# Performance work log

Measured on AMD Instinct MI355X. Metric: run time of the kernel, lower is better.

Reference implementation:

```python
"""Two-layer hybrid decoder trunk (YOCO-style dual path).

Layer 0 (self-decoder half): pre-RMSNorm -> one combined projection producing
q | k | v | per-head forget logits | SiLU gate -> QK-norm -> causal forgetting
attention (FoX: softmax logits plus cumulative log forget-gate bias, no rotary),
swept in 128-query blocks -> output * silu(gate) -> output projection -> residual.

Shared K/V: RMSNorm of the residual stream after the last A layer, one K/V
projection (4 KV heads), key QK-norm and partial rotary, computed once.

Layer 1 (cross-decoder half): pre-RMSNorm -> one combined projection producing
q | SiLU gate -> QK-norm, partial rotary (first 16 of 64 dims, theta 5e5) ->
sliding-window (128) grouped-query attention over the shared K/V with learned
per-head attention sinks, in banded 128-blocks -> output * silu(gate) ->
output projection -> residual.

Inputs: x (BATCH, SEQ, D_MODEL) float32, positions (SEQ,) int32, plus weights.
Output: (BATCH, SEQ, D_MODEL).
"""
import jax, jax.numpy as jnp
from jax import lax

D_MODEL = 1024
BATCH = 8
SEQ = 2048
DEPTH = 2

HEAD_DIM = 64
N_HEADS_A = D_MODEL // HEAD_DIM
WIDTH_A = N_HEADS_A * HEAD_DIM
N_Q_HEADS_B = D_MODEL // HEAD_DIM
N_KV_HEADS_B = 4
WIDTH_B = N_Q_HEADS_B * HEAD_DIM
KV_WIDTH_B = N_KV_HEADS_B * HEAD_DIM
WINDOW = 128
Q_BLOCK = 128
ROT_DIM = HEAD_DIM // 4
ROPE_THETA = 500000.0
EPS = 1e-6
N_A_LAYERS = DEPTH // 2
N_B_LAYERS = DEPTH - N_A_LAYERS


def rmsnorm(x, g):
    xf = x.astype(jnp.float32)
    y = xf * lax.rsqrt(jnp.mean(xf * xf, axis=-1, keepdims=True) + EPS)
    return (y * g.astype(jnp.float32)).astype(x.dtype)


def partial_rope(x, positions):
    x_rot, x_pass = x[..., :ROT_DIM], x[..., ROT_DIM:]
    half = ROT_DIM // 2
    inv_freq = jnp.power(jnp.float32(ROPE_THETA), -jnp.arange(0, ROT_DIM, 2, dtype=jnp.float32) / ROT_DIM)
    ang = positions.astype(jnp.float32)[:, None] * inv_freq[None, :]
    cos = jnp.cos(ang)[None, :, None, :]
    sin = jnp.sin(ang)[None, :, None, :]
    xr = x_rot.astype(jnp.float32)
    x1, x2 = xr[..., :half], xr[..., half:]
    rot = jnp.concatenate([x1 * cos - x2 * sin, x1 * sin + x2 * cos], axis=-1)
    return jnp.concatenate([rot.astype(x.dtype), x_pass], axis=-1)


def fox_attention(q, k, v, log_f):
    b, s, h, d = q.shape
    nb = s // Q_BLOCK
    scale = HEAD_DIM ** -0.5
    c = jnp.cumsum(log_f, axis=1)
    c_k = jnp.transpose(c, (0, 2, 1))
    q_blocks = jnp.moveaxis(q.reshape(b, nb, Q_BLOCK, h, d), 1, 0)
    c_blocks = jnp.moveaxis(c_k.reshape(b, h, nb, Q_BLOCK), 2, 0)
    k_pos = jnp.arange(s)

    def block(args):
        idx, qi, ci = args
        logits = jnp.einsum('bqhd,bkhd->bhqk', qi, k, preferred_element_type=jnp.float32) * scale
        logits = logits + ci[..., :, None] - c_k[..., None, :]
        q_pos = idx * Q_BLOCK + jnp.arange(Q_BLOCK)
        causal = k_pos[None, :] <= q_pos[:, None]
        logits = jnp.where(causal, logits, -jnp.inf)
        p = jax.nn.softmax(logits, axis=-1)
        return jnp.einsum('bhqk,bkhd->bqhd', p.astype(v.dtype), v)

    out = lax.map(block, (jnp.arange(nb), q_blocks, c_blocks))
    return jnp.moveaxis(out, 0, 1).reshape(b, s, h, d)


def swa_sink_attention(q, k, v, sinks):
    b, s, hq, d = q.shape
    hkv = k.shape[2]
    g = hq // hkv
    nb = s // WINDOW
    scale = HEAD_DIM ** -0.5
    qb = q.reshape(b, nb, WINDOW, hkv, g, d)
    pad = ((0, 0), (WINDOW, 0), (0, 0), (0, 0))
    kb = jnp.pad(k, pad).reshape(b, nb + 1, WINDOW, hkv, d)
    vb = jnp.pad(v, pad).reshape(b, nb + 1, WINDOW, hkv, d)
    k_band = jnp.concatenate([kb[:, :-1], kb[:, 1:]], axis=2)
    v_band = jnp.concatenate([vb[:, :-1], vb[:, 1:]], axis=2)
    logits = jnp.einsum('bnqhgd,bnkhd->bnhgqk', qb, k_band, preferred_element_type=jnp.float32) * scale
    diff = (jnp.arange(WINDOW)[:, None] + WINDOW) - jnp.arange(2 * WINDOW)[None, :]
    in_window = (diff >= 0) & (diff < WINDOW)
    k_abs = jnp.arange(nb)[:, None] * WINDOW + jnp.arange(2 * WINDOW)[None, :] - WINDOW
    valid = in_window[None] & (k_abs >= 0)[:, None, :]
    logits = jnp.where(valid[None, :, None, None], logits, -jnp.inf)
    sink = jnp.broadcast_to(sinks.astype(jnp.float32).reshape(1, 1, hkv, g, 1, 1), logits.shape[:-1] + (1,))
    probs = jax.nn.softmax(jnp.concatenate([logits, sink], axis=-1), axis=-1)[..., :-1]
    out = jnp.einsum('bnhgqk,bnkhd->bnqhgd', probs.astype(v.dtype), v_band)
    return out.reshape(b, s, hq, d)


def setup_inputs(seed: int = 0) -> dict:
    key = jax.random.key(seed)
    ks = jax.random.split(key, 20)
    f32 = jnp.float32
    in_a = 3 * WIDTH_A + N_HEADS_A + WIDTH_A
    in_b = WIDTH_B + WIDTH_B
    return {
        "x": jax.random.normal(ks[0], (BATCH, SEQ, D_MODEL), f32),
        "positions": jnp.arange(SEQ, dtype=jnp.int32),
        "norm_a_g": 1.0 + 0.02 * jax.random.normal(ks[1], (N_A_LAYERS, D_MODEL), f32),
        "w_in_a": jax.random.normal(ks[2], (N_A_LAYERS, D_MODEL, in_a), f32) * D_MODEL ** -0.5,
        "b_forget": 3.0 + 0.1 * jax.random.normal(ks[3], (N_A_LAYERS, N_HEADS_A), f32),
        "qnorm_a_g": 1.0 + 0.02 * jax.random.normal(ks[4], (N_A_LAYERS, HEAD_DIM), f32),
        "knorm_a_g": 1.0 + 0.02 * jax.random.normal(ks[5], (N_A_LAYERS, HEAD_DIM), f32),
        "w_out_a": jax.random.normal(ks[6], (N_A_LAYERS, WIDTH_A, D_MODEL), f32) * WIDTH_A ** -0.5,
        "kv_norm_g": 1.0 + 0.02 * jax.random.normal(ks[7], (D_MODEL,), f32),
        "w_kv": jax.random.normal(ks[8], (D_MODEL, 2 * KV_WIDTH_B), f32) * D_MODEL ** -0.5,
        "knorm_b_g": 1.0 + 0.02 * jax.random.normal(ks[9], (HEAD_DIM,), f32),
        "norm_b_g": 1.0 + 0.02 * jax.random.normal(ks[10], (N_B_LAYERS, D_MODEL), f32),
        "w_in_b": jax.random.normal(ks[11], (N_B_LAYERS, D_MODEL, in_b), f32) * D_MODEL ** -0.5,
        "qnorm_b_g": 1.0 + 0.02 * jax.random.normal(ks[12], (N_B_LAYERS, HEAD_DIM), f32),
        "sinks": 0.5 * jax.random.normal(ks[13], (N_B_LAYERS, N_Q_HEADS_B), f32),
        "w_out_b": jax.random.normal(ks[14], (N_B_LAYERS, WIDTH_B, D_MODEL), f32) * WIDTH_B ** -0.5,
    }


def reference(x, positions, norm_a_g, w_in_a, b_forget, qnorm_a_g, knorm_a_g, w_out_a,
              kv_norm_g, w_kv, knorm_b_g, norm_b_g, w_in_b, qnorm_b_g, sinks, w_out_b):
    b, s, _ = x.shape
    h = x
    k_shared = None
    v_shared = None
    for layer in range(DEPTH):
        if layer < N_A_LAYERS:
            i = layer
            u = rmsnorm(h, norm_a_g[i])
            proj = u @ w_in_a[i]
            q, k, v, f_logit, gate = jnp.split(
                proj, [WIDTH_A, 2 * WIDTH_A, 3 * WIDTH_A, 3 * WIDTH_A + N_HEADS_A], axis=-1)
            q = rmsnorm(q.reshape(b, s, N_HEADS_A, HEAD_DIM), qnorm_a_g[i])
            k = rmsnorm(k.reshape(b, s, N_HEADS_A, HEAD_DIM), knorm_a_g[i])
            v = v.reshape(b, s, N_HEADS_A, HEAD_DIM)
            log_f = jax.nn.log_sigmoid((f_logit + b_forget[i]).astype(jnp.float32))
            o = fox_attention(q, k, v, log_f).reshape(b, s, WIDTH_A)
            h = h + (o * jax.nn.silu(gate)) @ w_out_a[i]
        else:
            if layer == N_A_LAYERS:
                u_kv = rmsnorm(h, kv_norm_g)
                k_s, v_s = jnp.split(u_kv @ w_kv, [KV_WIDTH_B], axis=-1)
                k_shared = partial_rope(rmsnorm(k_s.reshape(b, s, N_KV_HEADS_B, HEAD_DIM), knorm_b_g), positions)
                v_shared = v_s.reshape(b, s, N_KV_HEADS_B, HEAD_DIM)
            j = layer - N_A_LAYERS
            u = rmsnorm(h, norm_b_g[j])
            q, gate = jnp.split(u @ w_in_b[j], [WIDTH_B], axis=-1)
            q = partial_rope(rmsnorm(q.reshape(b, s, N_Q_HEADS_B, HEAD_DIM), qnorm_b_g[j]), positions)
            o = swa_sink_attention(q, k_shared, v_shared, sinks[j]).reshape(b, s, WIDTH_B)
            h = h + (o * jax.nn.silu(gate)) @ w_out_b[j]
    return h
```

## Files before the change

kernel.hip:

```cpp
#define MK_CUTS 0
#define NAIVE_MASK 0
#include <hip/hip_runtime.h>
#include <stdint.h>
#include <cstdio>
#include <cmath>

typedef unsigned short bf16_t;
typedef short bf16x8 __attribute__((ext_vector_type(8)));
typedef float f32x4 __attribute__((ext_vector_type(4)));

constexpr int BATCH = 8, SEQ = 2048, DM = 1024, NH = 16, HD = 64, M = BATCH * SEQ;
constexpr int KVW = 256;
constexpr int NA = 4096;
constexpr int NB = 2560;
constexpr int WINA = 4112;
constexpr float EPS = 1e-6f;
constexpr float LOG2E = 1.4426950408889634f;
constexpr float C2 = 0.125f * LOG2E;

constexpr size_t MiB = 1u << 20;
constexpr size_t WS_CTL = 0;
constexpr size_t WS_WTA = 2 * MiB;
constexpr size_t WS_WTOA = 10 * MiB;
constexpr size_t WS_WTB = 12 * MiB;
// ... 272 lines not shown
    __device__ __forceinline__ void a_ready(const Unit&) const {}
    __device__ __forceinline__ void done(const Unit&) const {}
};


typedef float f32x2_t __attribute__((ext_vector_type(2))); typedef __bf16 bf16x2_t __attribute__((ext_vector_type(2)));
__device__ __forceinline__ unsigned cvtpk(float lo, float hi) { f32x2_t v = {lo, hi}; bf16x2_t b = __builtin_convertvector(v, bf16x2_t); return __builtin_bit_cast(unsigned, b); }
__device__ __forceinline__ float silu1(float v) { return v * __builtin_amdgcn_rcpf(1.0f + __builtin_amdgcn_exp2f(-1.4426950408889634f * v)); }
constexpr float EPI_EPS = 1e-6f, EPI_C2 = 0.125f * 1.4426950408889634f;

template <int LAYER> struct EpiProj {
    static constexpr bool PERM = true, AFTER_DRAIN = false;
    const float* rs;
    const float* gq; const float* gk; const float* rope;
    bf16_t* base;
    PG8_LAS float* xch;
    __device__ __forceinline__ void operator()(f32x4 (&acc)[2][2][4][2], const Unit& u, int wr, int wc, int fr, int fq) const {
        int kind, tcol, pitch; size_t doff;
        constexpr size_t Mi = (size_t)1 << 20;
        if (LAYER == 0) { kind = u.pn >> 2; tcol = (u.pn & 3) * 256; pitch = 1024; doff = (size_t)kind * (16 * Mi); }
        else { if (u.pn == 0) { kind = 1; tcol = 0; pitch = 256; doff = 32 * Mi; } else if (u.pn == 1) { kind = 2; tcol = 0; pitch = 256; doff = 36 * Mi; }
               else if (u.pn < 6) { kind = 0; tcol = (u.pn - 2) * 256; pitch = 1024; doff = 0; } else { kind = 3; tcol = (u.pn - 6) * 256; pitch = 1024; doff = 16 * Mi; } }
        bf16_t* dst = base + doff;
        const int rowl0 = wr * 64 + fr, row0 = u.pm * BM + rowl0;
#pragma unroll
        for (int ai = 0; ai < 2; ++ai)
#pragma unroll
            for (int m = 0; m < 4; ++m) { const int r = row0 + ai * HALF + m * 16; float rsv;
                if (LAYER == 0) rsv = rs[r]; else { const f32x4 pp = *(const f32x4*)(rs + (size_t)r * 4); rsv = 1.0f / sqrtf(((pp[0] + pp[1]) + (pp[2] + pp[3])) * (1.0f / 1024.0f) + EPI_EPS); }
#pragma unroll
                for (int bj = 0; bj < 2; ++bj) { acc[ai][bj][m][0] *= rsv; acc[ai][bj][m][1] *= rsv; } }
        bf16_t* dcol = dst + tcol + wc * 32 + 8 * fq;
        if (kind <= 1) {
#pragma unroll
            for (int ai = 0; ai < 2; ++ai)
#pragma unroll
                for (int m = 0; m < 4; ++m)
#pragma unroll
                    for (int bj = 0; bj < 2; ++bj) { const f32x4 a = acc[ai][bj][m][0], b = acc[ai][bj][m][1];
                        float ss = ((a[0] * a[0] + a[1] * a[1]) + (a[2] * a[2] + a[3] * a[3])) + ((b[0] * b[0] + b[1] * b[1]) + (b[2] * b[2] + b[3] * b[3]));
                        ss += __shfl_xor(ss, 16); ss += __shfl_xor(ss, 32);
                        if (fq == 0) xch[((ai * HALF + rowl0 + m * 16) * 2 + bj) * 4 + wc] = ss; }
            asm volatile("s_waitcnt lgkmcnt(0)" ::: "memory"); __builtin_amdgcn_s_barrier(); asm volatile("" ::: "memory");
            const float* g = kind == 0 ? gq : gk; const float sc = kind == 0 ? EPI_C2 : 1.0f;
            const int d0 = 32 * (wc & 1) + 8 * fq;
            const f32x4 g0 = *(const f32x4*)(g + d0) * sc, g1 = *(const f32x4*)(g + d0 + 4) * sc;
            const bool rot = LAYER == 1 && (wc & 1) == 0;
#pragma unroll
            for (int ai = 0; ai < 2; ++ai)
#pragma unroll
                for (int m = 0; m < 4; ++m) { const int r = row0 + ai * HALF + m * 16;
                    f32x4 cs0 = {}, cs1 = {}, sn0 = {}, sn1 = {};
                    if (rot) { const float* rp = rope + (size_t)(r & 2047) * 8; cs0 = *(const f32x4*)rp; cs1 = *(const f32x4*)(rp + 4); sn0 = *(const f32x4*)(rp + 16384); sn1 = *(const f32x4*)(rp + 16384 + 4); }
#pragma unroll
                    for (int bj = 0; bj < 2; ++bj) { const f32x2_t pr = *(const PG8_LAS f32x2_t*)(xch + ((ai * HALF + rowl0 + m * 16) * 2 + bj) * 4 + (wc & 2)); const float tot = pr[0] + pr[1];
                        const float hr = 1.0f / sqrtf(tot * (1.0f / 64.0f) + EPI_EPS);
                        f32x4 y0 = acc[ai][bj][m][0] * hr * g0, y1 = acc[ai][bj][m][1] * hr * g1;
                        if (rot) { f32x4 p0, p1;
#pragma unroll
                            for (int i = 0; i < 4; ++i) { p0[i] = __shfl_xor(y0[i], 16); p1[i] = __shfl_xor(y1[i], 16); }
                            if (fq == 0) { y0 = y0 * cs0 - p0 * sn0; y1 = y1 * cs1 - p1 * sn1; }
                            else if (fq == 1) { y0 = p0 * sn0 + y0 * cs0; y1 = p1 * sn1 + y1 * cs1; } }
                        u32x4 w; w.x = cvtpk(y0[0], y0[1]); w.y = cvtpk(y0[2], y0[3]); w.z = cvtpk(y1[0], y1[1]); w.w = cvtpk(y1[2], y1[3]);
                        *(u32x4*)(dcol + (size_t)r * pitch + bj * HALF) = w; }
                    asm volatile("" ::: "memory"); }
        } else {
#pragma unroll
            for (int ai = 0; ai < 2; ++ai)
#pragma unroll
                for (int m = 0; m < 4; ++m) { const int r = row0 + ai * HALF + m * 16;
#pragma unroll
                    for (int bj = 0; bj < 2; ++bj) { f32x4 y0 = acc[ai][bj][m][0], y1 = acc[ai][bj][m][1];
                        if (kind == 3) {
#pragma unroll
                            for (int i = 0; i < 4; ++i) { y0[i] = silu1(y0[i]); y1[i] = silu1(y1[i]); } }
                        u32x4 w; w.x = cvtpk(y0[0], y0[1]); w.y = cvtpk(y0[2], y0[3]); w.z = cvtpk(y1[0], y1[1]); w.w = cvtpk(y1[2], y1[3]);
                        *(u32x4*)(dcol + (size_t)r * pitch + bj * HALF) = w; } }
        }
    }
};

struct EpiRes1 {
    static constexpr bool PERM = false, AFTER_DRAIN = true;
    const float* x; float* out; bf16_t* hb; float* ss1;
    __device__ __forceinline__ void fused(f32x4 (&acc)[2][2][4][2], const Unit& u, int wr, int wc, int fr, int fq, PG8_LAS unsigned char* lds, int wid, int lane) const {
        PG8_LAS float* Pp = (PG8_LAS float*)lds;
        const int col0 = u.pn * BM + wc * 32 + 4 * fq;
#pragma unroll
        for (int ai = 0; ai < 2; ++ai)
#pragma unroll
            for (int m = 0; m < 4; ++m) { const int rl = ai * HALF + wr * 64 + m * 16 + fr; const size_t off = (size_t)(u.pm * BM + rl) * 1024 + col0; float ss = 0.f;
#pragma unroll
                for (int bj = 0; bj < 2; ++bj)
#pragma unroll
                    for (int n = 0; n < 2; ++n) { const f32x4 h = *(const f32x4*)(x + off + bj * HALF + n * 16) + acc[ai][bj][m][n];
                        *(f32x4*)(out + off + bj * HALF + n * 16) = h; ss += (h[0] * h[0] + h[1] * h[1]) + (h[2] * h[2] + h[3] * h[3]);
                        unsigned w0 = cvtpk(h[0], h[1]), w1 = cvtpk(h[2], h[3]); *(unsigned long long*)(hb + off + bj * HALF + n * 16) = (unsigned long long)w0 | ((unsigned long long)w1 << 32); }
                ss += __shfl_xor(ss, 16); ss += __shfl_xor(ss, 32);
                if (fq == 0) Pp[rl * 4 + wc] = ss;
                if (m & 1) asm volatile("" ::: "memory"); }
        asm volatile("s_waitcnt lgkmcnt(0)" ::: "memory"); __builtin_amdgcn_s_barrier(); asm volatile("" ::: "memory");
        const int t = wid * 64 + lane;
        if (t < 256) { const f32x4 pp = *(const PG8_LAS f32x4*)(Pp + t * 4); ss1[(size_t)(u.pm * BM + t) * 4 + u.pn] = (pp[0] + pp[1]) + (pp[2] + pp[3]); }
    }
};
struct EpiRes2 {
    static constexpr bool PERM = false, AFTER_DRAIN = true;
    float* out;
    __device__ __forceinline__ void fused(f32x4 (&acc)[2][2][4][2], const Unit& u, int wr, int wc, int fr, int fq, PG8_LAS unsigned char* lds, int wid, int lane) const {
        const int col0 = u.pn * BM + wc * 32 + 4 * fq;
#pragma unroll
        for (int ai = 0; ai < 2; ++ai)
#pragma unroll
            for (int m = 0; m < 4; ++m) { const size_t off = (size_t)(u.pm * BM + ai * HALF + wr * 64 + m * 16 + fr) * 1024 + col0;
#pragma unroll
                for (int bj = 0; bj < 2; ++bj)
#pragma unroll
                    for (int n = 0; n < 2; ++n) { float* o = out + off + bj * HALF + n * 16; *(f32x4*)o = *(const f32x4*)o + acc[ai][bj][m][n]; }
                if (m & 1) asm volatile("" ::: "memory"); }
    }
};

template <class Epi, class Sched, bool ALIGN_EPI = false, bool SP2 = false>
__device__ __forceinline__ void gemm_phase(PG8_LAS unsigned char* lds, const Gemm g, const Sched& S, const Epi& E) {
    int tid_ = threadIdx.x; asm volatile("" : "+v"(tid_));
    const int tid = tid_, wid = __builtin_amdgcn_readfirstlane(tid >> 6), lane = tid & 63, wr = wid >> 2, wc = wid & 3, fr = lane & 15, fq = lane >> 4;
    const int K = g.K, nt = K / BK;
    unsigned voffA[2], voffB[2];
#pragma unroll
    for (int i = 0; i < 2; ++i) { int R, C; stage_rc(tid * 16 + i * 8192, R, C); const int Rb = Epi::PERM ? ((R & ~31) + perm32(R & 31)) : R;
        voffA[i] = (unsigned)(R * K + C) * 2u; voffB[i] = (unsigned)(Rb * K + C) * 2u; }
    const size_t kstep = (size_t)(BK * 2);
    const size_t hstep = (size_t)HALF * K * 2;
    const size_t tstep = 2 * hstep;
    const unsigned ldsw = (unsigned)wid * 1024u;
    const int aoff = lds_byte(wr * 64 + fr, fq * 8), boff = lds_byte(wc * 32 + fr, fq * 8);
#define PG8_SA(b, h) (((b) * 2 + (h)) * HTB)
#define PG8_SB(b, h) ((4 + (b) * 2 + (h)) * HTB)
#define PG8_STAGE(bufoff, gbase, voff) do { _Pragma("unroll") for (int _i = 0; _i < 2; ++_i) \
        __builtin_amdgcn_global_load_lds((const unsigned*)((const char*)(gbase) + (voff)[_i]), (PG8_LAS unsigned*)(lds + (bufoff) + ldsw + _i * 8192), 16, 0, 0); } while (0)
#define PG8_LDA(dst, b, h) do { _Pragma("unroll") for (int m = 0; m < 4; ++m) _Pragma("unroll") for (int k = 0; k < 2; ++k) dst[m][k] = *(const PG8_LAS bf16x8*)(lds + PG8_SA(b, h) + aoff + m * 2048 + k * 1024); } while (0)
#define PG8_LDB(dst, b, h) do { _Pragma("unroll") for (int n = 0; n < 2; ++n) _Pragma("unroll") for (int k = 0; k < 2; ++k) dst[n][k] = *(const PG8_LAS bf16x8*)(lds + PG8_SB(b, h) + boff + n * 2048 + k * 1024); } while (0)
#define PG8_MMA(ai, bj, At, Bt) do { __builtin_amdgcn_s_setprio(1); _Pragma("unroll") for (int m = 0; m < 4; ++m) _Pragma("unroll") for (int n = 0; n < 2; ++n) _Pragma("unroll") for (int k = 0; k < 2; ++k) \
        acc[ai][bj][m][n] = __builtin_amdgcn_mfma_f32_16x16x32_bf16(Bt[n][k], At[m][k], acc[ai][bj][m][n], 0, 0, 0); __builtin_amdgcn_s_setprio(0); } while (0)
#define PG8_WAIT_V(n) asm volatile("s_waitcnt vmcnt(" #n ")" ::: "memory")
#define PG8_WAIT_L(n) asm volatile("s_waitcnt lgkmcnt(" #n ")" ::: "memory")
#define PG8_BAR __builtin_amdgcn_s_barrier()
#define PG8_SCHED __builtin_amdgcn_sched_barrier(0)
    Unit cur, nxt; int ui = 0;
    if (!S.next(0, cur)) return;
    f32x4 acc[2][2][4][2];
#pragma unroll
    for (int a = 0; a < 2; ++a)
#pragma unroll
        for (int b = 0; b < 2; ++b)
#pragma unroll
            for (int m = 0; m < 4; ++m)
#pragma unroll
                for (int n = 0; n < 2; ++n) acc[a][b][m][n] = (f32x4){0.f, 0.f, 0.f, 0.f};
    bf16x8 At[4][2], B0[2][2], B1[2][2];
    const char* cA = (const char*)g.A + (size_t)cur.pm * tstep; const char* cB = (const char*)g.Bt + (size_t)cur.pn * tstep;
    S.a_ready(cur);
    if constexpr (SP2) {
        PG8_STAGE(PG8_SB(0, 0), cB, voffB); PG8_STAGE(PG8_SB(0, 1), cB + hstep, voffB); PG8_STAGE(PG8_SA(0, 0), cA, voffA); PG8_STAGE(PG8_SA(0, 1), cA + hstep, voffA);
        if (wr == 1) PG8_BAR;
        PG8_WAIT_V(2); PG8_BAR;
        PG8_STAGE(PG8_SB(1, 0), cB + kstep, voffB); PG8_STAGE(PG8_SA(1, 0), cA + kstep, voffA); PG8_STAGE(PG8_SB(1, 1), cB + hstep + kstep, voffB);
        PG8_WAIT_V(6); PG8_BAR;
    } else {
        PG8_STAGE(PG8_SB(0, 0), cB, voffB); PG8_STAGE(PG8_SA(0, 0), cA, voffA); PG8_STAGE(PG8_SB(0, 1), cB + hstep, voffB); PG8_STAGE(PG8_SA(0, 1), cA + hstep, voffA);
        if (wr == 1) PG8_BAR;
        PG8_WAIT_V(4); PG8_BAR;
        PG8_STAGE(PG8_SB(1, 0), cB + kstep, voffB); PG8_STAGE(PG8_SA(1, 0), cA + kstep, voffA); PG8_STAGE(PG8_SB(1, 1), cB + hstep + kstep, voffB);
        PG8_WAIT_V(6); PG8_BAR;
    }
    for (;;) {
        const bool has_next = S.next(ui + 1, nxt);
        const char* nA = has_next ? (const char*)g.A + (size_t)nxt.pm * tstep : cA; const char* nB = has_next ? (const char*)g.Bt + (size_t)nxt.pn * tstep : cB;
        for (int t = 0; t < nt; t += 2) {
            const bool last = (t == nt - 2);
            const char* a1 = cA + (size_t)(t + 1) * kstep;
            const char* a2 = last ? nA : cA + (size_t)(t + 2) * kstep; const char* b2 = last ? nB : cB + (size_t)(t + 2) * kstep;
            const char* a3 = a2 + kstep; const char* b3 = b2 + kstep;
            if (last && has_next) S.a_ready(nxt);
            if constexpr (SP2) {
            PG8_LDB(B0, 0, 0); PG8_LDB(B1, 0, 1); PG8_SCHED; PG8_LDA(At, 0, 0); PG8_STAGE(PG8_SA(1, 1), a1 + hstep, voffA);
// ... 297 lines not shown
constexpr int RING_OFF = 0, RING_BYTES = 131072;
constexpr int LDSCTL_OFF = RING_BYTES, MISC_OFF = LDSCTL_OFF + 320;
constexpr int XCH_OFF = RING_BYTES + 1024;
constexpr int LDS_BYTES = 147456;
static_assert(XCH_OFF + 8192 <= LDS_BYTES && MISC_OFF + 128 <= XCH_OFF, "LDS map");

#define GAS __attribute__((address_space(1)))
#define LAS __attribute__((address_space(3)))
typedef unsigned v4u __attribute__((ext_vector_type(4)));
typedef GAS unsigned gu32;
#define RLX_AGENT __ATOMIC_RELAXED, __HIP_MEMORY_SCOPE_AGENT
#define LDS_WAIT() asm volatile("s_waitcnt lgkmcnt(0)" ::: "memory")
#define VM_WAIT() asm volatile("s_waitcnt vmcnt(0)" ::: "memory")
__device__ __forceinline__ unsigned pk2(float lo, float hi) { return f2bf(lo) | (f2bf(hi) << 16); }

#define XB_TMO      128
#define XB_XCNT(j)  (256  + 64 * (j))
#define XB_XSUB(j)  (1280 + 64 * (j))
#define XB_XGEN(j)  (2304 + 64 * (j))
#define XB_TOP      3328
#define XB_TOPGEN   3392
#define XCD_BAR_WORDS 3456
#define XB_SPIN_CAP (1u << 18)

__device__ __forceinline__ unsigned xb_ld(unsigned* p)              { return __hip_atomic_load(p, __ATOMIC_RELAXED, __HIP_MEMORY_SCOPE_AGENT); }
__device__ __forceinline__ unsigned xb_add(unsigned* p, unsigned v) { return __hip_atomic_fetch_add(p, v, __ATOMIC_RELAXED, __HIP_MEMORY_SCOPE_AGENT); }
__device__ __forceinline__ unsigned xb_xcc_id() { return (unsigned)__builtin_amdgcn_s_getreg((3 << 11) | 20) & 0xFu; }
#define XB_SPIN(cond, bar) do { unsigned _sp = 0; while (cond) { __builtin_amdgcn_s_sleep(1); \
    if ((++_sp & 255u) == 0u) { if (xb_ld(&(bar)[XB_TMO])) break; if (_sp > XB_SPIN_CAP) { atomicAdd(&(bar)[XB_TMO], 1u); break; } } } } while (0)

struct XcdBarrier {
    unsigned* bar; unsigned x;
    volatile LAS unsigned* st;
};

__device__ __forceinline__ XcdBarrier xcd_barrier_post(unsigned* bar, volatile LAS unsigned* st) {
    XcdBarrier b; b.bar = bar; b.x = xb_xcc_id(); b.st = st;
    if (threadIdx.x == 0) (void)xb_add(&bar[XB_XCNT(b.x)], 1u);
    return b;
}
__device__ __forceinline__ void xcd_barrier_complete(unsigned* bar, unsigned x, unsigned& nloc, unsigned& nx) {
    const unsigned G = gridDim.x * gridDim.y * gridDim.z;
    unsigned sum, cnt, mine, sp = 0u;
    for (;;) {
        sum = 0u; cnt = 0u; mine = 0u;
#pragma unroll
        for (unsigned j = 0; j < 16; ++j) { const unsigned c = xb_ld(&bar[XB_XCNT(j)]); sum += c; cnt += (c > 0u) ? 1u : 0u; mine = (j == x) ? c : mine; }
        if (sum == G) break;
        __builtin_amdgcn_s_sleep(1);
        if ((++sp & 255u) == 0u) { if (xb_ld(&bar[XB_TMO])) break; if (sp > XB_SPIN_CAP) { atomicAdd(&bar[XB_TMO], 1u); break; } }
    }
    nloc = mine > 0u ? mine : 1u; nx = cnt > 0u ? cnt : 1u;
}

__device__ __forceinline__ void xcd_barrier(const XcdBarrier& b) {
    asm volatile("s_waitcnt vmcnt(0)" ::: "memory");
    __syncthreads();
    if (threadIdx.x == 0) {
        unsigned* bar = b.bar;
        __builtin_amdgcn_s_waitcnt(0);
        unsigned nloc = b.st[0], nx = b.st[1];
        if (nloc == 0u) { xcd_barrier_complete(bar, b.x, nloc, nx); b.st[0] = nloc; b.st[1] = nx; }
        const unsigned old = xb_add(&bar[XB_XSUB(b.x)], 1u);
        const unsigned gen = old / nloc;
        if (old + 1u == (gen + 1u) * nloc) {
            __builtin_amdgcn_fence(__ATOMIC_RELEASE, "agent");
            asm volatile("s_waitcnt vmcnt(0)" ::: "memory");
            const unsigned og = xb_add(&bar[XB_TOP], 1u);
            const unsigned tg = og / nx;
            if (og + 1u == (tg + 1u) * nx) xb_add(&bar[XB_TOPGEN], 1u);
            else XB_SPIN(xb_ld(&bar[XB_TOPGEN]) == tg, bar);
            __builtin_amdgcn_fence(__ATOMIC_ACQUIRE, "agent");
            xb_add(&bar[XB_XGEN(b.x)], 1u);
            asm volatile("s_waitcnt vmcnt(0)" ::: "memory");
        } else {
            XB_SPIN(xb_ld(&bar[XB_XGEN(b.x)]) == gen, bar);
            __builtin_amdgcn_fence(__ATOMIC_ACQUIRE, "agent");
            asm volatile("s_waitcnt vmcnt(0)" ::: "memory");
        }
    }
    __syncthreads();
}

struct Frame {
    LAS unsigned char* lds;
    volatile LAS unsigned* MISC;
    gu32* ctl;
    int tid, lane, wave;
    int vcu, G;
};

__device__ __forceinline__ void p0_transpose_item(const float* W, int ldw, int col0, const float* gain, bf16_t* WT, LAS float* scr, int k0, int lane) {
    float w[32];
#pragma unroll
    for (int i = 0; i < 32; ++i) w[i] = W[(size_t)(k0 + 2 * i + (lane >> 5)) * ldw + col0 + (lane & 31)];
    const int c = lane & 7;
    f32x4 g0 = {1.f, 1.f, 1.f, 1.f}, g1 = g0;
    if (gain) { g0 = *(const f32x4*)(gain + k0 + 8 * c); g1 = *(const f32x4*)(gain + k0 + 8 * c + 4); }
#pragma unroll
    for (int i = 0; i < 32; ++i) { const int kk = 2 * i + (lane >> 5); scr[kk * 32 + ((lane & 31) ^ (((kk >> 3) & 7) << 2))] = w[i]; }
    LDS_WAIT(); asm volatile("" ::: "memory");
#pragma unroll
    for (int j = 0; j < 4; ++j) { const int n = (lane >> 3) + 8 * j; const LAS float* s = scr + (8 * c) * 32 + (n ^ (c << 2));
        v4u o; o.x = pk2(s[0 * 32] * g0[0], s[1 * 32] * g0[1]); o.y = pk2(s[2 * 32] * g0[2], s[3 * 32] * g0[3]); o.z = pk2(s[4 * 32] * g1[0], s[5 * 32] * g1[1]); o.w = pk2(s[6 * 32] * g1[2], s[7 * 32] * g1[3]);
        *(GAS v4u*)(WT + (size_t)n * 1024 + k0 + 8 * c) = o; }
    LDS_WAIT(); asm volatile("" ::: "memory");
}
__device__ __forceinline__ void p0_rows4(Frame& F, const P& p, int m0, const LAS float* WFl) {
    bf16_t* XB = (bf16_t*)(p.ws + WS_XB); float* RS0 = (float*)(p.ws + WS_RS0); float* LF = (float*)(p.ws + WS_LF);
    const int lane = F.lane;
    f32x4 v[4][4]; float rstd[4];
#pragma unroll
    for (int r = 0; r < 4; ++r) { const f32x4* xr = (const f32x4*)(p.x + (size_t)(m0 + r) * 1024) + lane; float ss = 0.f;
#pragma unroll
        for (int j = 0; j < 4; ++j) { v[r][j] = xr[64 * j]; ss += (v[r][j][0] * v[r][j][0] + v[r][j][1] * v[r][j][1]) + (v[r][j][2] * v[r][j][2] + v[r][j][3] * v[r][j][3]); }
        ss = wave_sum(ss); rstd[r] = 1.0f / sqrtf(ss * (1.0f / 1024.0f) + EPS); }
#pragma unroll
    for (int r = 0; r < 4; ++r)
#pragma unroll
        for (int j = 0; j < 4; ++j) { uint2 o; o.x = pk2(v[r][j][0], v[r][j][1]); o.y = pk2(v[r][j][2], v[r][j][3]); *(uint2*)(XB + (size_t)(m0 + r) * 1024 + 4 * (lane + 64 * j)) = o; }
    float a[64];
#pragma unroll
    for (int i = 0; i < 64; ++i) a[i] = 0.f;
#pragma unroll
    for (int h = 0; h < 16; ++h)
#pragma unroll
        for (int j = 0; j < 4; ++j) { const f32x4 w = *(const LAS f32x4*)(WFl + h * 1024 + 4 * (lane + 64 * j));
#pragma unroll
            for (int r = 0; r < 4; ++r) a[r * 16 + h] += (v[r][j][0] * w[0] + v[r][j][1] * w[1]) + (v[r][j][2] * w[2] + v[r][j][3] * w[3]);
            if (j == 3) asm volatile("" ::: "memory"); }
#define TR_STEP(OFF) { const bool up = (lane & OFF) != 0; _Pragma("unroll") for (int i = 0; i < OFF; ++i) { const float keep = up ? a[i + OFF] : a[i]; const float send = up ? a[i] : a[i + OFF]; a[i] = keep + __shfl_xor(send, OFF); } }
    TR_STEP(32) TR_STEP(16) TR_STEP(8) TR_STEP(4) TR_STEP(2) TR_STEP(1)
#undef TR_STEP
    const int rsel = lane >> 4, h = lane & 15;
    const float rsd = rsel == 0 ? rstd[0] : rsel == 1 ? rstd[1] : rsel == 2 ? rstd[2] : rstd[3];
    const float z = a[0] * rsd + p.b_forget[h];
    const float lf = fminf(z, 0.f) - log1pf(expf(-fabsf(z)));
    const int row = m0 + rsel, b = row / SEQ, s = row % SEQ;
    LF[((size_t)b * 16 + h) * SEQ + s] = lf;
    if (lane < 4) RS0[m0 + lane] = lane == 0 ? rstd[0] : lane == 1 ? rstd[1] : lane == 2 ? rstd[2] : rstd[3];
}
__device__ __forceinline__ void p0_prologue(Frame& F, const P& p) {
    bf16_t* WTA = (bf16_t*)(p.ws + WS_WTA); bf16_t* WTOA = (bf16_t*)(p.ws + WS_WTOA); bf16_t* WTB = (bf16_t*)(p.ws + WS_WTB); bf16_t* WTOB = (bf16_t*)(p.ws + WS_WTOB);
    LAS float* scr = (LAS float*)(F.lds + RING_OFF + F.wave * 8192);
    LAS float* WFl = (LAS float*)(F.lds + RING_OFF + 65536);
    const int gw = F.vcu * NWAVES + F.wave, NGW = F.G * NWAVES;
    { float wv[32], gv[32];
#pragma unroll
      for (int i = 0; i < 32; ++i) { const int e = F.tid + i * (NWAVES * 64), k = e >> 4, h = e & 15; wv[i] = p.w_in_a[(size_t)k * WINA + 3072 + h]; gv[i] = p.norm_a_g[k]; }
#pragma unroll
      for (int i = 0; i < 32; ++i) { const int e = F.tid + i * (NWAVES * 64), k = e >> 4, h = e & 15; WFl[h * 1024 + k] = gv[i] * wv[i]; } }
    __syncthreads();
    for (int rg = gw; rg < M / 4; rg += NGW) p0_rows4(F, p, rg * 4, WFl);
    constexpr int I_A = 16 * 128, I_OA = 16 * 32, I_KV = 16 * 16, I_B = 16 * 64, I_OB = 16 * 32, NITEMS = I_A + I_OA + I_KV + I_B + I_OB;
    for (int it = gw; it < NITEMS; it += NGW) {
        int r = it;
        if (r < I_A) { const int kb = r / 128, n0 = 32 * (r % 128); p0_transpose_item(p.w_in_a, WINA, n0 + (n0 >= 3072 ? 16 : 0), p.norm_a_g, WTA + (size_t)n0 * 1024, scr, 64 * kb, F.lane); continue; } r -= I_A;
        if (r < I_OA) { const int kb = r / 32, n0 = 32 * (r % 32); p0_transpose_item(p.w_out_a, 1024, n0, nullptr, WTOA + (size_t)n0 * 1024, scr, 64 * kb, F.lane); continue; } r -= I_OA;
        if (r < I_KV) { const int kb = r / 16, n0 = 32 * (r % 16); p0_transpose_item(p.w_kv, 512, n0, p.kv_norm_g, WTB + (size_t)n0 * 1024, scr, 64 * kb, F.lane); continue; } r -= I_KV;
        if (r < I_B) { const int kb = r / 64, n0 = 32 * (r % 64); p0_transpose_item(p.w_in_b, 2048, n0, p.norm_b_g, WTB + (size_t)(512 + n0) * 1024, scr, 64 * kb, F.lane); continue; } r -= I_B;
        { const int kb = r / 32, n0 = 32 * (r % 32); p0_transpose_item(p.w_out_b, 1024, n0, nullptr, WTOB + (size_t)n0 * 1024, scr, 64 * kb, F.lane); }
    }
    { const int gt = (F.G - 1 - F.vcu) * (NWAVES * 64) + F.tid;
      if (gt < 2048 * 8) { float* ROPE = (float*)(p.ws + WS_ROPE); const int s = gt >> 3, f = gt & 7; double sn, cs; sincos_d((double)p.positions[s] * p.invf[f], sn, cs); ROPE[gt] = (float)cs; ROPE[2048 * 8 + gt] = (float)sn; } }
    __syncthreads();
}
// ... 4 lines not shown
        const int bh = job >> 1, half = job & 1;
        const f32x4 v = *(const f32x4*)(LF + (size_t)bh * SEQ + F.tid * 4);
        const double l0 = (double)v[0], l1 = l0 + (double)v[1], l2 = l1 + (double)v[2], l3 = l2 + (double)v[3]; double incl = l3;
#pragma unroll
        for (int o = 1; o < 64; o <<= 1) { const double t = __shfl_up(incl, o); if (F.lane >= o) incl += t; }
        if (F.lane == 63) wsum[F.wave] = incl;
        __syncthreads();
        double base = 0.0;
#pragma unroll
        for (int w = 0; w < NWAVES; ++w) { const double t = wsum[w]; if (w < F.wave) base += t; }
        const double excl = base + incl - l3, L2E = 1.4426950408889634;
        if ((F.tid >> 8) == half) *(f32x4*)(CK2 + (size_t)bh * SEQ + F.tid * 4) = (f32x4){(float)((excl + l0) * L2E), (float)((excl + l1) * L2E), (float)((excl + l2) * L2E), (float)((excl + l3) * L2E)};
        __syncthreads();
    }
}
template <int MODE> __device__ __forceinline__ attn_body::AUnit attn_unit_of(int pv, int i) {
    attn_body::AUnit u;
    if (MODE == 0) { const int bh = pv >> 1, s = pv & 1, qb = (i == 0) ? s : (i == 1) ? 3 - s : (i == 2) ? 4 + s : 7 - s;
        u.b = bh >> 4; u.kvh = bh & 15; u.hq = bh & 15; u.q0 = 256 * qb; u.T0 = 0; }
    else { const int j = pv & 7, kvh = (pv >> 3) & 3, b = pv >> 5, qb = 2 * j + (i >> 1), hp = i & 1;
        u.b = b; u.kvh = kvh; u.hq = kvh * 4 + hp * 2; u.q0 = 128 * qb; u.T0 = qb > 0 ? 2 * qb - 2 : 0; }
    return u;
}
template <int MODE> __device__ __forceinline__ void attn_phase(Frame& F, const P& p, char* lds, bool dry) {
    typedef attn_body::bf16 abf;
    abf* Q = (abf*)(p.ws + (MODE ? WS_K0 : WS_Q0)); const abf* K = (const abf*)(p.ws + (MODE ? WS_G0 : WS_K0)); const abf* V = (const abf*)(p.ws + (MODE ? WS_G0 + 8 * MiB : WS_V0)); const abf* G = (const abf*)(p.ws + (MODE ? WS_V0 : WS_G0));
    abf* O = dry ? (abf*)(p.ws + WS_DUMMY) : Q;
    const float* ckb = (const float*)(p.ws + WS_CK2);
    attn_body::bf16x8 qr[4];
    const int n_units = F.vcu < 256 ? 4 * ((255 - F.vcu) / F.G + 1) : 0;
#pragma unroll 1
    for (int k = 0; k < n_units; ++k) {
        const int pv = F.vcu + (k >> 2) * F.G, pvn = F.vcu + ((k + 1) >> 2) * F.G;
        const attn_body::AUnit u = attn_unit_of<MODE>(pv, k & 3), un = attn_unit_of<MODE>(pvn, (k + 1) & 3);
        attn_body::attn_unit<MODE>(u, un, k > 0, k + 1 < n_units, qr, Q, K, V, G, O, ckb, p.sinks, lds);
    }
}

#ifndef PROBE_PHASE
#define PROBE_PHASE (-1)
#endif
#ifndef PROBE_REPS
#define PROBE_REPS 0
#endif
#define REPLOOP(k) for (int rep_ = (PROBE_PHASE == (k)) ? -(PROBE_REPS) : 0; rep_ <= 0; ++rep_)
#define DRY (rep_ < 0)
#define REPSEAM(k) do { if (DRY) xcd_barrier(bar); else SEAM(k); } while (0)
struct Args { P p; int ph_lo, ph_hi, li, pad; };
__global__ void __launch_bounds__(NWAVES * 64, 2) mk_fwd(Args args) {
    extern __shared__ __attribute__((aligned(16))) unsigned char lds[];
    const P& p = args.p;
    Frame F;
    F.lds = (LAS unsigned char*)lds;
    F.MISC = (volatile LAS unsigned*)(F.lds + MISC_OFF);
    F.tid = threadIdx.x; F.lane = F.tid & 63; F.wave = __builtin_amdgcn_readfirstlane(F.tid >> 6);
    F.G = gridDim.x; { const int bx = blockIdx.x; F.vcu = (F.G % 8 == 0) ? (bx % 8) * (F.G / 8) + bx / 8 : bx; }
    F.ctl = (gu32*)(p.ws + WS_CTL);
    for (int u = F.tid; u < (XCH_OFF - LDSCTL_OFF) / 4; u += NWAVES * 64) ((LAS unsigned*)(F.lds + LDSCTL_OFF))[u] = 0u;
    __syncthreads();
    const int lo = args.ph_lo, hi = args.ph_hi;
    XcdBarrier bar; bar.bar = (unsigned*)(F.ctl + CW_BAR) + args.li * XCD_BAR_WORDS; bar.x = 0; bar.st = nullptr;
    if (hi - lo > 1 || PROBE_REPS > 0) bar = xcd_barrier_post((unsigned*)(F.ctl + CW_BAR) + args.li * XCD_BAR_WORDS, F.MISC + 8);
#ifndef PHASE_MASK
#define PHASE_MASK 127
#endif
#define IN(k) (((PHASE_MASK >> (k)) & 1) && lo <= (k) && (k) < hi)
#define SEAM(k) do { if (IN(k) && IN((k) + 1)) xcd_barrier(bar); } while (0)
    PG8_LAS float* xch = (PG8_LAS float*)(F.lds + XCH_OFF);

    if (IN(0)) REPLOOP(0) { p0_prologue(F, p); REPSEAM(0); }

    if (IN(1)) REPLOOP(1) {
        p1_scan(F, p);
        pg8::Gemm g{(const pg8::bf16_t*)(p.ws + WS_XB), (const pg8::bf16_t*)(p.ws + WS_WTA), M, NA, 1024}; pg8::StaticOrder S; S.init(M, NA, F.G, (int)blockIdx.x);
        pg8::EpiProj<0> E{(const float*)(p.ws + WS_RS0), p.qnorm_a_g, p.knorm_a_g, nullptr, (pg8::bf16_t*)(p.ws + WS_Q0), xch};
        pg8::gemm_phase<pg8::EpiProj<0>, pg8::StaticOrder, true, true>(F.lds + RING_OFF, g, S, E);
        REPSEAM(1);
    }
    if (IN(2)) { static_assert(attn_body::ATTN_LDS_BYTES <= RING_BYTES, "attention body geometry vs frame"); REPLOOP(2) { attn_phase<0>(F, p, (char*)lds + RING_OFF, DRY); REPSEAM(2); } }
    if (IN(3)) REPLOOP(3) {
        pg8::Gemm g{(const pg8::bf16_t*)(p.ws + WS_Q0), (const pg8::bf16_t*)(p.ws + WS_WTOA), M, 1024, 1024}; pg8::StaticOrder S; S.init(M, 1024, F.G, (int)blockIdx.x);
        pg8::EpiRes1 E{p.x, p.out, (pg8::bf16_t*)(p.ws + WS_XB), (float*)(p.ws + WS_SS1)};
        pg8::gemm_phase<pg8::EpiRes1, pg8::StaticOrder, false, true>(F.lds + RING_OFF, g, S, E);
        REPSEAM(3);
    }
    if (IN(4)) REPLOOP(4) {
        pg8::Gemm g{(const pg8::bf16_t*)(p.ws + WS_XB), (const pg8::bf16_t*)(p.ws + WS_WTB), M, NB, 1024}; pg8::StaticOrder S; S.init(M, NB, F.G, (int)blockIdx.x);
        pg8::EpiProj<1> E{(const float*)(p.ws + WS_SS1), p.qnorm_b_g, p.knorm_b_g, (const float*)(p.ws + WS_ROPE), (pg8::bf16_t*)(p.ws + WS_K0), xch};
        static_assert(WS_K0 - WS_Q0 == 32 * MiB && WS_V0 - WS_K0 == 32 * MiB && WS_G0 - WS_V0 == 32 * MiB, "EpiProj's output offsets");
        pg8::gemm_phase<pg8::EpiProj<1>, pg8::StaticOrder, true, true>(F.lds + RING_OFF, g, S, E);
        REPSEAM(4);
    }
    if (IN(5)) REPLOOP(5) { attn_phase<1>(F, p, (char*)lds + RING_OFF, DRY); REPSEAM(5); }
    if (IN(6)) REPLOOP(6) {
        pg8::Gemm g{(const pg8::bf16_t*)(p.ws + WS_K0), (const pg8::bf16_t*)(p.ws + WS_WTOB), M, 1024, 1024}; pg8::StaticOrder S; S.init(M, 1024, F.G, (int)blockIdx.x);
        pg8::EpiRes2 E{DRY ? (float*)(p.ws + WS_DUMMY) : p.out};
        pg8::gemm_phase<pg8::EpiRes2, pg8::StaticOrder, false, true>(F.lds + RING_OFF, g, S, E);
        if (DRY) xcd_barrier(bar);
    }
#undef IN
#undef SEAM
}

#ifndef MK_CUTS
#define MK_CUTS 0
#endif
#ifndef NAIVE_MASK
#define NAIVE_MASK 0
#endif
extern "C" void kernel_launch(void* const* d_in, const int* in_sizes, int n_in, void* d_out, int out_size, void* d_ws, size_t ws_size, hipStream_t stream) {
    static int grid = 0;
    if (grid == 0) {
        if (n_in != 16 || out_size != M * DM || ws_size < WS_DUMMY + 64 * MiB) { fprintf(stderr, "kernel_launch: unexpected shapes (n_in %d out %d ws %zu); nothing launched\n", n_in, out_size, ws_size); grid = -1; return; }
        int dev = 0, cus = 0, per_cu = 0;
        if (hipGetDevice(&dev) != hipSuccess || hipDeviceGetAttribute(&cus, hipDeviceAttributeMultiprocessorCount, dev) != hipSuccess) { fprintf(stderr, "kernel_launch: hipGetDevice / hipDeviceGetAttribute failed\n"); grid = -1; return; }
        if (hipFuncSetAttribute((const void*)mk_fwd, hipFuncAttributeMaxDynamicSharedMemorySize, LDS_BYTES) != hipSuccess) { fprintf(stderr, "kernel_launch: hipFuncSetAttribute failed\n"); grid = -1; return; }
        if (hipOccupancyMaxActiveBlocksPerMultiprocessor(&per_cu, (const void*)mk_fwd, NWAVES * 64, LDS_BYTES) != hipSuccess || per_cu < 1)
            fprintf(stderr, "kernel_launch: note: the occupancy query reports %d workgroups per CU\n", per_cu);
        (void)hipGetLastError();
        grid = cus;
        if (grid != 256) fprintf(stderr, "kernel_launch: %d CUs; this kernel is built for 256 (one 256x256 unit per workgroup in the out-projection phases)\n", grid);
    }
    if (grid < 0) return;
    if (hipMemsetAsync((char*)d_ws + WS_CTL, 0, CTL_ZERO_BYTES, stream) != hipSuccess) { fprintf(stderr, "kernel_launch: hipMemsetAsync of the control words failed\n"); return; }
    Args a{};
    P& p = a.p;
    p.x = (const float*)d_in[0]; p.positions = (const int*)d_in[1]; p.norm_a_g = (const float*)d_in[2]; p.w_in_a = (const float*)d_in[3]; p.b_forget = (const float*)d_in[4];
    p.qnorm_a_g = (const float*)d_in[5]; p.knorm_a_g = (const float*)d_in[6]; p.w_out_a = (const float*)d_in[7]; p.kv_norm_g = (const float*)d_in[8]; p.w_kv = (const float*)d_in[9];
    p.knorm_b_g = (const float*)d_in[10]; p.norm_b_g = (const float*)d_in[11]; p.w_in_b = (const float*)d_in[12]; p.qnorm_b_g = (const float*)d_in[13]; p.sinks = (const float*)d_in[14];
    p.w_out_b = (const float*)d_in[15]; p.out = (float*)d_out; p.ws = (unsigned char*)d_ws;
    for (int i = 0; i < 8; ++i) p.invf[i] = std::pow(500000.0, -(double)i / 8.0);
    int lo = 0, li = 0;
    for (int ph = 0; ph < N_PHASES; ++ph) {
        const bool naive = (NAIVE_MASK >> ph) & 1;
        if (naive) {
            switch (ph) {
                case 0: k_prep_weights<<<2048, 256, 0, stream>>>(p); k_prep_x<<<M / 4, 256, 0, stream>>>(p); break;
                case 1: k_scan<<<BATCH * NH, 256, 0, stream>>>(p); k_gemm_naive<0><<<dim3(NA / 64, M / 64), 256, 0, stream>>>(p); break;
                case 2: k_attn_naive<0><<<dim3(SEQ / 64, BATCH * NH), 256, 0, stream>>>(p); break;
                case 3: k_gemm_naive<1><<<dim3(1024 / 64, M / 64), 256, 0, stream>>>(p); k_rowstat<<<M / 4, 256, 0, stream>>>(p); break;
                case 4: k_gemm_naive<2><<<dim3(NB / 64, M / 64), 256, 0, stream>>>(p); break;
                case 5: k_attn_naive<1><<<dim3(SEQ / 64, BATCH * NH), 256, 0, stream>>>(p); break;
                default: k_gemm_naive<3><<<dim3(1024 / 64, M / 64), 256, 0, stream>>>(p); break;
            }
            lo = ph + 1; continue;
        }
        const bool cut_after = (ph == N_PHASES - 1) || ((MK_CUTS >> ph) & 1) || ((NAIVE_MASK >> (ph + 1)) & 1);
        if (cut_after) {
            a.ph_lo = lo; a.ph_hi = ph + 1; a.li = li++;
            hipLaunchKernelGGL(mk_fwd, dim3(grid), dim3(NWAVES * 64), LDS_BYTES, stream, a);
            const hipError_t le = hipPeekAtLastError();
            if (le != hipSuccess) { fprintf(stderr, "kernel_launch: launch of phases [%d,%d) failed: %s\n", lo, ph + 1, hipGetErrorName(le)); break; }
            lo = ph + 1;
        }
    }
}
```

Measured before the change: 544.4 us.

## Defer fp32 residual stores past grid barrier with partial vmcnt wait

The residual epilogue of the layer-0 output projection now writes the fp32 residual to the output buffer only after the bf16 copy and the row sum-of-squares partials. The barrier between that GEMM and the next projection waits with vmcnt(32), so the trailing fp32 output stores can still be in flight while the cross-block barrier runs. The next phase reads only the bf16 copy and the sum-of-squares partials, so these late stores sit off the critical path. The risk is that the fixed count of 32 trailing stores must match the compiler's actual store ordering, or needed writes could go unfenced.

```diff
diff --git a/kernel.hip b/kernel.hip
--- a/kernel.hip
+++ b/kernel.hip
@@ -378,6 +378,7 @@
 
 struct EpiRes1 {
     static constexpr bool PERM = false, AFTER_DRAIN = true;
+    static constexpr int LATE_STORES = 32;
     const float* x; float* out; bf16_t* hb; float* ss1;
     __device__ __forceinline__ void fused(f32x4 (&acc)[2][2][4][2], const Unit& u, int wr, int wc, int fr, int fq, PG8_LAS unsigned char* lds, int wid, int lane) const {
         PG8_LAS float* Pp = (PG8_LAS float*)lds;
@@ -389,8 +390,8 @@
 #pragma unroll
                 for (int bj = 0; bj < 2; ++bj)
 #pragma unroll
-                    for (int n = 0; n < 2; ++n) { const f32x4 h = *(const f32x4*)(x + off + bj * HALF + n * 16) + acc[ai][bj][m][n];
-                        *(f32x4*)(out + off + bj * HALF + n * 16) = h; ss += (h[0] * h[0] + h[1] * h[1]) + (h[2] * h[2] + h[3] * h[3]);
+                    for (int n = 0; n < 2; ++n) { const f32x4 h = *(const f32x4*)(x + off + bj * HALF + n * 16) + acc[ai][bj][m][n]; acc[ai][bj][m][n] = h;
+                        ss += (h[0] * h[0] + h[1] * h[1]) + (h[2] * h[2] + h[3] * h[3]);
                         unsigned w0 = cvtpk(h[0], h[1]), w1 = cvtpk(h[2], h[3]); *(unsigned long long*)(hb + off + bj * HALF + n * 16) = (unsigned long long)w0 | ((unsigned long long)w1 << 32); }
                 ss += __shfl_xor(ss, 16); ss += __shfl_xor(ss, 32);
                 if (fq == 0) Pp[rl * 4 + wc] = ss;
@@ -398,6 +399,16 @@
         asm volatile("s_waitcnt lgkmcnt(0)" ::: "memory"); __builtin_amdgcn_s_barrier(); asm volatile("" ::: "memory");
         const int t = wid * 64 + lane;
         if (t < 256) { const f32x4 pp = *(const PG8_LAS f32x4*)(Pp + t * 4); ss1[(size_t)(u.pm * BM + t) * 4 + u.pn] = (pp[0] + pp[1]) + (pp[2] + pp[3]); }
+        asm volatile("" ::: "memory");
+#pragma unroll
+        for (int ai = 0; ai < 2; ++ai)
+#pragma unroll
+            for (int m = 0; m < 4; ++m) { const size_t off = (size_t)(u.pm * BM + ai * HALF + wr * 64 + m * 16 + fr) * 1024 + col0;
+#pragma unroll
+                for (int bj = 0; bj < 2; ++bj)
+#pragma unroll
+                    for (int n = 0; n < 2; ++n) *(f32x4*)(out + off + bj * HALF + n * 16) = acc[ai][bj][m][n]; }
+        asm volatile("" ::: "memory");
     }
 };
 struct EpiRes2 {
@@ -861,6 +872,34 @@
     __syncthreads();
 }
 
+template <int NLATE> __device__ __forceinline__ void xcd_barrier_late(const XcdBarrier& b) {
+    asm volatile("s_waitcnt vmcnt(%0)" :: "n"(NLATE) : "memory");
+    asm volatile("s_waitcnt lgkmcnt(0)" ::: "memory"); __builtin_amdgcn_s_barrier(); asm volatile("" ::: "memory");
+    if (threadIdx.x == 0) {
+        unsigned* bar = b.bar;
+        unsigned nloc = b.st[0], nx = b.st[1];
+        if (nloc == 0u) { xcd_barrier_complete(bar, b.x, nloc, nx); b.st[0] = nloc; b.st[1] = nx; }
+        const unsigned old = xb_add(&bar[XB_XSUB(b.x)], 1u);
+        const unsigned gen = old / nloc;
+        if (old + 1u == (gen + 1u) * nloc) {
+            __builtin_amdgcn_fence(__ATOMIC_RELEASE, "agent");
+            asm volatile("s_waitcnt vmcnt(0)" ::: "memory");
+            const unsigned og = xb_add(&bar[XB_TOP], 1u);
+            const unsigned tg = og / nx;
+            if (og + 1u == (tg + 1u) * nx) xb_add(&bar[XB_TOPGEN], 1u);
+            else XB_SPIN(xb_ld(&bar[XB_TOPGEN]) == tg, bar);
+            __builtin_amdgcn_fence(__ATOMIC_ACQUIRE, "agent");
+            xb_add(&bar[XB_XGEN(b.x)], 1u);
+            asm volatile("s_waitcnt vmcnt(0)" ::: "memory");
+        } else {
+            XB_SPIN(xb_ld(&bar[XB_XGEN(b.x)]) == gen, bar);
+            __builtin_amdgcn_fence(__ATOMIC_ACQUIRE, "agent");
+            asm volatile("s_waitcnt vmcnt(0)" ::: "memory");
+        }
+    }
+    asm volatile("s_waitcnt lgkmcnt(0)" ::: "memory"); __builtin_amdgcn_s_barrier(); asm volatile("" ::: "memory");
+}
+
 struct Frame {
     LAS unsigned char* lds;
     volatile LAS unsigned* MISC;
@@ -1031,7 +1070,7 @@
         pg8::Gemm g{(const pg8::bf16_t*)(p.ws + WS_Q0), (const pg8::bf16_t*)(p.ws + WS_WTOA), M, 1024, 1024}; pg8::StaticOrder S; S.init(M, 1024, F.G, (int)blockIdx.x);
         pg8::EpiRes1 E{p.x, p.out, (pg8::bf16_t*)(p.ws + WS_XB), (float*)(p.ws + WS_SS1)};
         pg8::gemm_phase<pg8::EpiRes1, pg8::StaticOrder, false, true>(F.lds + RING_OFF, g, S, E);
-        REPSEAM(3);
+        if (DRY) xcd_barrier(bar); else if (IN(3) && IN(4)) xcd_barrier_late<pg8::EpiRes1::LATE_STORES>(bar);
     }
     if (IN(4)) REPLOOP(4) {
         pg8::Gemm g{(const pg8::bf16_t*)(p.ws + WS_XB), (const pg8::bf16_t*)(p.ws + WS_WTB), M, NB, 1024}; pg8::StaticOrder S; S.init(M, NB, F.G, (int)blockIdx.x);
```

After: 543.0 us. About the same (-0.3%).
